# Kernel optimization log

Hardware: AMD Instinct MI355X
Metric: run time of the kernel (lower is better)

## Reference

```python
import math
import jax, jax.numpy as jnp
from jax import lax

D_MODEL = 1024
BATCH = 8
SEQ = 2048
DEPTH = 2

D_S5 = 256
S5_GROUP = 16
S5_GROUPS = D_S5 // S5_GROUP
S5_STATE = 64
D_RG = 256
RG_BLOCKS = 8
RG_BLOCK = D_RG // RG_BLOCKS
RG_CONV = 4
RG_C = 8.0
N_HEADS = 8
N_KV_HEADS = 2
HEAD_DIM = 64
D_ATTN = N_HEADS * HEAD_DIM
KV_DIM = N_KV_HEADS * HEAD_DIM
Q_PER_KV = N_HEADS // N_KV_HEADS
IDX_HEADS = 8
IDX_DIM = 64
TOPK_MAX = 256
Q_BLOCK = 128
D_MIX = D_S5 + D_RG + D_ATTN
ROPE_THETA = 10000.0
D_FF = -(-8 * D_MODEL // (3 * 256)) * 256
D_PLE = 256
ALPHA = (2.0 * DEPTH) ** 0.25
BETA = (8.0 * DEPTH) ** -0.25
LN_EPS = 1e-5
IN_SIZES = (D_S5, D_RG, D_RG, D_ATTN, KV_DIM, KV_DIM, IDX_HEADS * IDX_DIM, IDX_DIM, IDX_HEADS)
N_IN = sum(IN_SIZES)


def _split_points():
    pts, acc = [], 0
    for s in IN_SIZES[:-1]:
        acc += s
        pts.append(acc)
    return pts


def layer_norm(x, g, b):
    xf = x.astype(jnp.float32)
    mu = jnp.mean(xf, axis=-1, keepdims=True)
    var = jnp.mean(jnp.square(xf - mu), axis=-1, keepdims=True)
    return ((xf - mu) * lax.rsqrt(var + LN_EPS) * g + b).astype(x.dtype)


def rope_tables(positions, dim):
    inv = ROPE_THETA ** (-jnp.arange(0, dim, 2, dtype=jnp.float32) / dim)
    ang = positions.astype(jnp.float32)[..., None] * inv
    return jnp.cos(ang)[:, :, None, :], jnp.sin(ang)[:, :, None, :]


def rope(x, cos, sin):
    cos = cos.astype(x.dtype)
    sin = sin.astype(x.dtype)
    x1, x2 = jnp.split(x, 2, axis=-1)
    return jnp.concatenate([x1 * cos - x2 * sin, x2 * cos + x1 * sin], axis=-1)


def _complex_linear_combine(e1, e2):
    a1r, a1i, b1r, b1i = e1
    a2r, a2i, b2r, b2i = e2
    ar = a2r * a1r - a2i * a1i
    ai = a2r * a1i + a2i * a1r
    br = a2r * b1r - a2i * b1i + b2r
    bi = a2r * b1i + a2i * b1r + b2i
    return ar, ai, br, bi


def _real_linear_combine(e1, e2):
    a1, b1 = e1
    a2, b2 = e2
    return a2 * a1, a2 * b1 + b2


def s5_mixer(u, lam_re, lam_im, log_step, b_re, b_im, c_re, c_im, d_skip, w_glu, b_glu):
    bsz, L, _ = u.shape
    uf = u.astype(jnp.float32)
    ug = uf.reshape(bsz, L, S5_GROUPS, S5_GROUP)
    lr = lam_re.astype(jnp.float32)
    li = lam_im.astype(jnp.float32)
    step = jnp.exp(log_step.astype(jnp.float32))[:, None]
    mag = jnp.exp(lr * step)
    ar = mag * jnp.cos(li * step)
    ai = mag * jnp.sin(li * step)
    den = lr * lr + li * li
    nr, ni = ar - 1.0, ai
    cr = (nr * lr + ni * li) / den
    ci = (ni * lr - nr * li) / den
    br = b_re.astype(jnp.float32)
    bi = b_im.astype(jnp.float32)
    bbr = cr[..., None] * br - ci[..., None] * bi
    bbi = cr[..., None] * bi + ci[..., None] * br
    bu_r = jnp.einsum('blgc,gpc->blgp', ug, bbr)
    bu_i = jnp.einsum('blgc,gpc->blgp', ug, bbi)
    a_r = jnp.broadcast_to(ar, bu_r.shape)
    a_i = jnp.broadcast_to(ai, bu_r.shape)
    _, _, xr, xi = lax.associative_scan(_complex_linear_combine, (a_r, a_i, bu_r, bu_i), axis=1)
    y = (jnp.einsum('blgp,gcp->blgc', xr, c_re.astype(jnp.float32))
         - jnp.einsum('blgp,gcp->blgc', xi, c_im.astype(jnp.float32)))
    y = y.reshape(bsz, L, D_S5) + d_skip.astype(jnp.float32) * uf
    y = jax.nn.gelu(y)
    y = y * jax.nn.sigmoid(y @ w_glu.astype(jnp.float32) + b_glu.astype(jnp.float32))
    return y.astype(u.dtype)


def rglru_mixer(xr, gate, conv_w, conv_b, wa, ba, wx, bx, lam):
    bsz, L, _ = xr.shape
    xpad = jnp.pad(xr, ((0, 0), (RG_CONV - 1, 0), (0, 0)))
    xc = conv_b
    for k in range(RG_CONV):
        xc = xc + conv_w[k] * xpad[:, k:k + L]
    xb = xc.reshape(bsz, L, RG_BLOCKS, RG_BLOCK)
    r = jax.nn.sigmoid(jnp.einsum('blhi,hij->blhj', xb, wa).reshape(bsz, L, D_RG) + ba)
    ig = jax.nn.sigmoid(jnp.einsum('blhi,hij->blhj', xb, wx).reshape(bsz, L, D_RG) + bx)
    log_a = -RG_C * r.astype(jnp.float32) * jax.nn.softplus(-lam.astype(jnp.float32))
    a = jnp.exp(log_a)
    mult = jnp.sqrt(-jnp.expm1(2.0 * log_a))
    bvals = mult * (ig * xc).astype(jnp.float32)
    _, h = lax.associative_scan(_real_linear_combine, (a, bvals), axis=1)
    return h.astype(xr.dtype) * jax.nn.gelu(gate)


def dsa_mixer(q, k, v, qi, ki, wi, positions):
    bsz, L, _ = q.shape
    q = q.reshape(bsz, L, N_HEADS, HEAD_DIM)
    k = k.reshape(bsz, L, N_KV_HEADS, HEAD_DIM)
    v = v.reshape(bsz, L, N_KV_HEADS, HEAD_DIM)
    qi = qi.reshape(bsz, L, IDX_HEADS, IDX_DIM)
    cos, sin = rope_tables(positions, HEAD_DIM)
    q = rope(q, cos, sin)
    k = rope(k, cos, sin)
    qi = rope(qi, cos, sin)
    ki = rope(ki[:, :, None, :], cos, sin)[:, :, 0]
    top = min(TOPK_MAX, L // 4)
    nblk = L // Q_BLOCK
    q_b = q.reshape(bsz, nblk, Q_BLOCK, N_KV_HEADS, Q_PER_KV, HEAD_DIM).transpose(1, 0, 2, 3, 4, 5)
    qi_b = qi.reshape(bsz, nblk, Q_BLOCK, IDX_HEADS, IDX_DIM).transpose(1, 0, 2, 3, 4)
    wi_b = wi.reshape(bsz, nblk, Q_BLOCK, IDX_HEADS).transpose(1, 0, 2, 3)
    key_pos = jnp.arange(L)
    idx_scale = (IDX_HEADS * IDX_DIM) ** -0.5
    att_scale = HEAD_DIM ** -0.5

    def block(args):
        blk, qb, qib, wib = args
        t = blk * Q_BLOCK + jnp.arange(Q_BLOCK)
        causal = key_pos[None, :] <= t[:, None]
        rel = jax.nn.relu(jnp.einsum('bthd,bsd->bths', qib, ki).astype(jnp.float32))
        score = jnp.einsum('bths,bth->bts', rel, wib.astype(jnp.float32)) * idx_scale
        score = jnp.where(causal[None], score, -jnp.inf)
        _, idx = lax.top_k(score, top)
        valid = idx <= t[None, :, None]
        k_sel = jax.vmap(lambda kk, ii: kk[ii])(k, idx)
        v_sel = jax.vmap(lambda vv, ii: vv[ii])(v, idx)
        logits = jnp.einsum('btgrd,btkgd->btgrk', qb, k_sel).astype(jnp.float32) * att_scale
        logits = jnp.where(valid[:, :, None, None, :], logits, -jnp.inf)
        probs = jax.nn.softmax(logits, axis=-1).astype(v.dtype)
        o = jnp.einsum('btgrk,btkgd->btgrd', probs, v_sel)
        return o.reshape(bsz, Q_BLOCK, D_ATTN)

    out = lax.map(block, (jnp.arange(nblk), q_b, qi_b, wi_b))
    return out.transpose(1, 0, 2, 3).reshape(bsz, L, D_ATTN)


def setup_inputs(seed: int = 0) -> dict:
    key = jax.random.key(seed)
    ks = iter(jax.random.split(key, 48))
    f32 = jnp.float32

    def nrm(shape, scale):
        return scale * jax.random.normal(next(ks), shape, f32)

    x = nrm((BATCH, SEQ, D_MODEL), 1.0)
    p = nrm((DEPTH, BATCH, SEQ, D_PLE), 1.0)
    offs = jax.random.randint(next(ks), (BATCH, 1), 0, 4096, dtype=jnp.int32)
    positions = (offs + jnp.arange(SEQ, dtype=jnp.int32)[None, :]).astype(jnp.int32)
    ln_emb_g = 1.0 + nrm((D_MODEL,), 0.02)
    ln_emb_b = nrm((D_MODEL,), 0.02)
    w_in = nrm((DEPTH, D_MODEL, N_IN), D_MODEL ** -0.5)
    s5_lam_re = -0.5 + nrm((DEPTH, S5_GROUPS, S5_STATE), 0.01)
    s5_lam_im = math.pi * jnp.arange(S5_STATE, dtype=f32) + nrm((DEPTH, S5_GROUPS, S5_STATE), 0.01)
    s5_log_step = jax.random.uniform(next(ks), (DEPTH, S5_GROUPS), f32, math.log(1e-3), math.log(1e-1))
    s5_b_re = nrm((DEPTH, S5_GROUPS, S5_STATE, S5_GROUP), (2 * S5_GROUP) ** -0.5)
    s5_b_im = nrm((DEPTH, S5_GROUPS, S5_STATE, S5_GROUP), (2 * S5_GROUP) ** -0.5)
    s5_c_re = nrm((DEPTH, S5_GROUPS, S5_GROUP, S5_STATE), S5_STATE ** -0.5)
    s5_c_im = nrm((DEPTH, S5_GROUPS, S5_GROUP, S5_STATE), S5_STATE ** -0.5)
    s5_d = nrm((DEPTH, D_S5), 1.0)
    s5_w_glu = nrm((DEPTH, D_S5, D_S5), D_S5 ** -0.5)
    s5_b_glu = nrm((DEPTH, D_S5), 0.02)
    rg_conv_w = nrm((DEPTH, RG_CONV, D_RG), RG_CONV ** -0.5)
    rg_conv_b = nrm((DEPTH, D_RG), 0.02)
    rg_wa = nrm((DEPTH, RG_BLOCKS, RG_BLOCK, RG_BLOCK), RG_BLOCK ** -0.5)
    rg_ba = nrm((DEPTH, D_RG), 0.02)
    rg_wx = nrm((DEPTH, RG_BLOCKS, RG_BLOCK, RG_BLOCK), RG_BLOCK ** -0.5)
    rg_bx = nrm((DEPTH, D_RG), 0.02)
    a_c = jax.random.uniform(next(ks), (DEPTH, D_RG), f32, 0.9, 0.999)
    a0 = a_c ** (1.0 / RG_C)
    rg_lam = jnp.log(a0) - jnp.log1p(-a0)
    w_out = nrm((DEPTH, D_MIX, D_MODEL), BETA * D_MIX ** -0.5)
    ln1_g = 1.0 + nrm((DEPTH, D_MODEL), 0.02)
    ln1_b = nrm((DEPTH, D_MODEL), 0.02)
    ffn_w_up = nrm((DEPTH, D_MODEL, 2 * D_FF), D_MODEL ** -0.5)
    ffn_w_down = nrm((DEPTH, D_FF, D_MODEL), BETA * D_FF ** -0.5)
    ple_w_gate = nrm((DEPTH, D_MODEL, D_MODEL), D_MODEL ** -0.5)
    ple_w_proj = nrm((DEPTH, D_PLE, D_MODEL), BETA * D_PLE ** -0.5)
    ln2_g = 1.0 + nrm((DEPTH, D_MODEL), 0.02)
    ln2_b = nrm((DEPTH, D_MODEL), 0.02)
    return {
        "x": x, "p": p, "positions": positions,
        "ln_emb_g": ln_emb_g, "ln_emb_b": ln_emb_b, "w_in": w_in,
        "s5_lam_re": s5_lam_re, "s5_lam_im": s5_lam_im, "s5_log_step": s5_log_step,
        "s5_b_re": s5_b_re, "s5_b_im": s5_b_im, "s5_c_re": s5_c_re, "s5_c_im": s5_c_im,
        "s5_d": s5_d, "s5_w_glu": s5_w_glu, "s5_b_glu": s5_b_glu,
        "rg_conv_w": rg_conv_w, "rg_conv_b": rg_conv_b, "rg_wa": rg_wa, "rg_ba": rg_ba,
        "rg_wx": rg_wx, "rg_bx": rg_bx, "rg_lam": rg_lam,
        "w_out": w_out, "ln1_g": ln1_g, "ln1_b": ln1_b,
        "ffn_w_up": ffn_w_up, "ffn_w_down": ffn_w_down,
        "ple_w_gate": ple_w_gate, "ple_w_proj": ple_w_proj,
        "ln2_g": ln2_g, "ln2_b": ln2_b,
    }


def reference(x, p, positions, ln_emb_g, ln_emb_b, w_in,
              s5_lam_re, s5_lam_im, s5_log_step, s5_b_re, s5_b_im, s5_c_re, s5_c_im,
              s5_d, s5_w_glu, s5_b_glu,
              rg_conv_w, rg_conv_b, rg_wa, rg_ba, rg_wx, rg_bx, rg_lam,
              w_out, ln1_g, ln1_b, ffn_w_up, ffn_w_down, ple_w_gate, ple_w_proj,
              ln2_g, ln2_b):
    pts = _split_points()
    h = layer_norm(x, ln_emb_g, ln_emb_b)
    for i in range(DEPTH):
        proj = h @ w_in[i]
        u_s5, x_rg, g_rg, q, k, v, qi, ki, wi = jnp.split(proj, pts, axis=-1)
        y_s5 = s5_mixer(u_s5, s5_lam_re[i], s5_lam_im[i], s5_log_step[i], s5_b_re[i], s5_b_im[i],
                        s5_c_re[i], s5_c_im[i], s5_d[i], s5_w_glu[i], s5_b_glu[i])
        y_rg = rglru_mixer(x_rg, g_rg, rg_conv_w[i], rg_conv_b[i], rg_wa[i], rg_ba[i],
                           rg_wx[i], rg_bx[i], rg_lam[i])
        y_at = dsa_mixer(q, k, v, qi, ki, wi, positions)
        mix = jnp.concatenate([y_s5, y_rg, y_at], axis=-1) @ w_out[i]
        h = layer_norm(ALPHA * h + mix, ln1_g[i], ln1_b[i])
# ... rest of the reference not shown
```

## Files before the change

### kernel.hip

```cpp
#include <hip/hip_runtime.h>
#include <hip/hip_cooperative_groups.h>
#include <cstdio>
#include <cstdint>
namespace cg = cooperative_groups;
namespace pg8 {
#define PG8_LAS __attribute__((address_space(3)))
typedef unsigned short bf16_t;
typedef short bf16x8 __attribute__((ext_vector_type(8)));
typedef float f32x4 __attribute__((ext_vector_type(4)));
typedef unsigned u32x4 __attribute__((ext_vector_type(4)));
constexpr int BM = 256, BK = 64, HALF = 128, HTB = HALF * BK * 2  , STAGE_BYTES = 8 * HTB, NXCD = 8, WGM = 8;

__host__ __device__ __forceinline__ int lds_byte(int r, int c) { const int st = (r >> 4) * 2 + (c >> 5), rr = r & 15, cc = c & 31, ob = rr * 64 + cc * 2; return st * 1024 + (ob ^ (((ob >> 9) & 1) << 5)); }
__host__ __device__ __forceinline__ void stage_rc(int b, int& R, int& C) { const int st = b / 1024, sb = b % 1024, swz = sb ^ (((sb >> 9) & 1) << 5); R = (st >> 1) * 16 + swz / 64; C = (st & 1) * 32 + (swz % 64) / 2; }
__host__ __device__ __forceinline__ int perm32(int rho) { const int n = rho >> 4, i = rho & 15; return 8 * (i >> 2) + 4 * n + (i & 3); }

struct Unit { int pm, pn; };
struct Gemm { const bf16_t* A; const bf16_t* Bt; int M, N, K; };

struct StaticOrder {
    int nM, nN, nwg, G, c;
    __host__ __device__ void init(int M, int N, int G_, int c_) { nM = M / BM; nN = N / BM; nwg = nM * nN; G = G_; c = c_; }
    __host__ __device__ bool next(int i, Unit& u) const {
        const long L = (long)i * G + c; if (L >= nwg) return false;
// ... 486 lines not shown
    int lane = c.lane; asm volatile("" : "+v"(lane));
    const int w = c.wave, fr = lane & 15, fq = lane >> 4;
    {
        const int cs = chunk & 31; const f32x2_t* sp = (const f32x2_t*)(c.ws + WS_S5S) + (size_t)(chunk - cs) * 1024;
#pragma unroll
        for (int s = 0; s < 2; ++s) { const int gp = (2 * w + s) * 64 + lane; const f32x4 lm = ((const f32x4*)(tb + TAB_LAM))[gp]; float xr = 0.f, xi = 0.f;
            for (int k = 0; k < cs; ++k) { const f32x2_t sv = sp[(size_t)k * 1024 + gp]; const float nr = lm[2] * xr - lm[3] * xi + sv[0], ni = lm[2] * xi + lm[3] * xr + sv[1]; xr = nr; xi = ni; }
            S.xr[s] = xr; S.xi[s] = xi; }
    }
    const unsigned char* cmp = tb + TAB_CM + ((size_t)((2 * w) * 16 + fr) * 128 + 8 * fq) * 2;
    const float* dsk = INF_(13, float) + L * 256;
    float dk[2]; dk[0] = dsk[(2 * w) * 16 + fr]; dk[1] = dsk[(2 * w + 1) * 16 + fr];
    __syncthreads();
    LAS unsigned char* xs = c.lds + S5_XS + w * 8192;
#pragma unroll 1
    for (int sb = 0; sb < 4; ++sb) {
#pragma unroll 1
        for (int tt = 0; tt < 16; ++tt) {
            s5_step(c, S, sb * 16 + tt);
#pragma unroll
            for (int s = 0; s < 2; ++s) *(LAS unsigned*)(xs + (tt * 2 + s) * 256 + lane * 4) = pkbf(S.xr[s], S.xi[s]);
        }
#pragma unroll
        for (int s = 0; s < 2; ++s) {
            f32x4 acc = {0.f, 0.f, 0.f, 0.f};
#pragma unroll
            for (int ks = 0; ks < 4; ++ks) { const bf16x8 af = *(const LAS bf16x8*)(xs + (fr * 2 + s) * 256 + (32 * ks + 8 * fq) * 2);
                const bf16x8 cmf = *(const bf16x8*)(cmp + s * 4096 + ks * 64);
                acc = __builtin_amdgcn_mfma_f32_16x16x32_bf16(af, cmf, acc, 0, 0, 0); }
            const int g = 2 * w + s;
#pragma unroll
            for (int i = 0; i < 4; ++i) { const int t = sb * 16 + 4 * fq + i; const float uv = bf2f(*(const LAS unsigned short*)(c.lds + t * 512 + (g * 16 + fr) * 2));
                const float y = gelu_tanh(acc[i] + dk[s] * uv);
                *(LAS unsigned short*)(c.lds + S5_YP + (t * S5_YP_STRIDE + g * 16 + fr) * 2) = (unsigned short)(pkbf(y, 0.f) & 0xffffu); }
        }
    }
    __syncthreads();
    {
        const bf16_t* GT = (const bf16_t*)(c.ws + WS_W + (size_t)L * W_LAYER + OW_GLU);
        f32x4 z[4][2];
#pragma unroll
        for (int tb_ = 0; tb_ < 4; ++tb_) { z[tb_][0] = (f32x4){0.f, 0.f, 0.f, 0.f}; z[tb_][1] = (f32x4){0.f, 0.f, 0.f, 0.f}; }
#pragma unroll 1
        for (int ks = 0; ks < 8; ++ks) {
            bf16x8 bfr[2];
#pragma unroll
            for (int nt = 0; nt < 2; ++nt) bfr[nt] = *(const bf16x8*)(GT + (size_t)(32 * w + 16 * nt + fr) * 256 + 32 * ks + 8 * fq);
#pragma unroll
            for (int tb_ = 0; tb_ < 4; ++tb_) { const bf16x8 af = *(const LAS bf16x8*)(c.lds + S5_YP + ((16 * tb_ + fr) * S5_YP_STRIDE + 32 * ks + 8 * fq) * 2);
#pragma unroll
                for (int nt = 0; nt < 2; ++nt) z[tb_][nt] = __builtin_amdgcn_mfma_f32_16x16x32_bf16(af, bfr[nt], z[tb_][nt], 0, 0, 0); }
        }
        const float* bg = INF_(15, float) + L * 256; bf16_t* Y = (bf16_t*)(c.ws + WS_Y);
#pragma unroll
        for (int nt = 0; nt < 2; ++nt) { const int n = 32 * w + 16 * nt + fr; const float bgn = bg[n];
#pragma unroll
            for (int tb_ = 0; tb_ < 4; ++tb_)
#pragma unroll
                for (int i = 0; i < 4; ++i) { const int t = 16 * tb_ + 4 * fq + i; const float yp = bf2f(*(const LAS unsigned short*)(c.lds + S5_YP + (t * S5_YP_STRIDE + n) * 2));
                    Y[(size_t)(chunk * 64 + t) * D + n] = (bf16_t)(pkbf(yp * sigmoidf_(z[tb_][nt][i] + bgn), 0.f) & 0xffffu); } }
    }
    __syncthreads();
}

__device__ __forceinline__ void rg_pass1_unit(const Ctx& c, int L, int u) {
    int tid_ = c.tid; asm volatile("" : "+v"(tid_));
    const int j = tid_ & 255, half = tid_ >> 8, m0 = u * 64, tl0 = half * 32;
    const float* X = (const float*)(c.ws + WS_XRG);
    const float* cw = INF_(16, float) + L * 1024; const float cb = INF_(17, float)[L * 256 + j];
    const float w0 = cw[j], w1 = cw[256 + j], w2 = cw[512 + j], w3 = cw[768 + j];
    LAS float* xc = (LAS float*)c.lds;
    {
        const int mm = m0 + tl0; const bool seq_start = ((mm & 2047) == 0);
        float x0 = seq_start ? 0.f : X[(size_t)(mm - 3) * 256 + j], x1 = seq_start ? 0.f : X[(size_t)(mm - 2) * 256 + j], x2 = seq_start ? 0.f : X[(size_t)(mm - 1) * 256 + j];
        for (int t = 0; t < 32; ++t) { const float x3 = X[(size_t)(mm + t) * 256 + j]; xc[(tl0 + t) * 256 + j] = cb + w0 * x0 + w1 * x1 + w2 * x2 + w3 * x3; x0 = x1; x1 = x2; x2 = x3; }
    }
    const int hb = j >> 5, jj = j & 31;
    float wa[32], wx[32];
    { const float* WA = INF_(18, float) + (size_t)L * 8192 + hb * 1024; const float* WX = INF_(20, float) + (size_t)L * 8192 + hb * 1024;
#pragma unroll
      for (int i = 0; i < 32; ++i) { wa[i] = WA[i * 32 + jj]; wx[i] = WX[i * 32 + jj]; } }
    const float ba = INF_(19, float)[L * 256 + j], bx = INF_(21, float)[L * 256 + j];
    const float sp = ((const float*)(c.ws + WS_TAB + (size_t)L * TAB_LAYER + TAB_SP))[j];
    float* RA = (float*)(c.ws + WS_RA); float* RB = (float*)(c.ws + WS_RB);
    __syncthreads();
    for (int t = 0; t < 32; ++t) { const int tl = tl0 + t; float ra = ba, rx = bx;
#pragma unroll
        for (int i4 = 0; i4 < 8; ++i4) { const f32x4 xv = *(const LAS f32x4*)(xc + tl * 256 + hb * 32 + 4 * i4);
#pragma unroll
            for (int q = 0; q < 4; ++q) { ra = fmaf(xv[q], wa[4 * i4 + q], ra); rx = fmaf(xv[q], wx[4 * i4 + q], rx); } }
        const float r = sigmoidf_(ra), ig = sigmoidf_(rx), xcv = xc[tl * 256 + j];
        const float log_a = -8.0f * r * sp, a = expf(log_a), mult = sqrtf(-expm1f(2.0f * log_a));
        RA[(size_t)(m0 + tl) * 256 + j] = a; RB[(size_t)(m0 + tl) * 256 + j] = mult * (ig * xcv); }
    __syncthreads();
}
__device__ __forceinline__ void rg_scan_unit(const Ctx& c, int u) {
    int tid_ = c.tid; asm volatile("" : "+v"(tid_));
    const int b = u >> 3, hb = u & 7, jj = tid_ & 31, seg = tid_ >> 5, j = hb * 32 + jj;
    const float* RA = (const float*)(c.ws + WS_RA) + (size_t)(b * 2048 + seg * 128) * 256 + j; const float* RB = (const float*)(c.ws + WS_RB) + (size_t)(b * 2048 + seg * 128) * 256 + j;
    float A = 1.f, Hh = 0.f;
#pragma unroll 8
    for (int t = 0; t < 128; ++t) { const float a = RA[(size_t)t * 256], bv = RB[(size_t)t * 256]; Hh = fmaf(a, Hh, bv); A *= a; }
    LAS float* ex = (LAS float*)c.lds;
    ex[(seg * 32 + jj) * 2] = A; ex[(seg * 32 + jj) * 2 + 1] = Hh;
    __syncthreads();
    float h = 0.f;
    for (int s = 0; s < seg; ++s) h = fmaf(ex[(s * 32 + jj) * 2], h, ex[(s * 32 + jj) * 2 + 1]);
    const bf16_t* G = (const bf16_t*)(c.ws + WS_GRG) + (size_t)(b * 2048 + seg * 128) * 256 + j; bf16_t* Y = (bf16_t*)(c.ws + WS_Y) + (size_t)(b * 2048 + seg * 128) * D + 256 + j;
#pragma unroll 8
    for (int t = 0; t < 128; ++t) { const float a = RA[(size_t)t * 256], bv = RB[(size_t)t * 256]; h = fmaf(a, h, bv);
        Y[(size_t)t * D] = (bf16_t)(pkbf(h * gelu_tanh(bf2f(G[(size_t)t * 256])), 0.f) & 0xffffu); }
    __syncthreads();
}

constexpr int IDX_STRIDE = 2064;
static_assert(16 * IDX_STRIDE * 4 <= LDS_BYTES, "indexer lds");
template <int NR>
__device__ __forceinline__ void select_row(const LAS float* row, int nk, int lane, unsigned* selrow) {
    float v[NR];
#pragma unroll
    for (int r = 0; r < NR; ++r) { const int idx = 64 * r + lane; v[r] = idx < nk ? row[idx] : -INFINITY; }
    float mx = -INFINITY, mn = INFINITY;
#pragma unroll
    for (int r = 0; r < NR; ++r) { mx = fmaxf(mx, v[r]); mn = fminf(mn, v[r] == -INFINITY ? INFINITY : v[r]); }
    mx = wave_max(mx); mn = wave_min(mn);
    float lo = mn, hi = mx, thr = 0.f; bool tie = false; int cgt = 0;
    {
        int ch = 0;
#pragma unroll
        for (int r = 0; r < NR; ++r) ch += (v[r] >= hi) ? 1 : 0;
        ch = wave_sum_i(ch);
        if (ch >= 256) { tie = true; lo = hi; cgt = 0; }
        else {
            cgt = ch;
            for (;;) {
                const float mid = lo + 0.5f * (hi - lo);
                if (!(mid > lo) || !(mid < hi)) { tie = true; break; }
                int cm = 0;
#pragma unroll
                for (int r = 0; r < NR; ++r) cm += (v[r] >= mid) ? 1 : 0;
                cm = wave_sum_i(cm);
                if (cm == 256) { thr = mid; break; }
                if (cm > 256) lo = mid; else { hi = mid; cgt = cm; }
            }
        }
    }
    unsigned long long mine = 0ull;
    if (!tie) {
#pragma unroll
        for (int r = 0; r < NR; ++r) { const unsigned long long mk = __ballot(v[r] >= thr); if (lane == r) mine = mk; }
    } else {
        int need = 256 - cgt, base = 0;
#pragma unroll
        for (int r = 0; r < NR; ++r) { const unsigned long long tm = __ballot(v[r] == lo); const int rank = base + __builtin_popcountll(tm & ((1ull << lane) - 1ull));
            const unsigned long long mk = __ballot(v[r] > lo || (v[r] == lo && rank < need)); base += __builtin_popcountll(tm); if (lane == r) mine = mk; }
    }
    if (lane < 32) *(unsigned long long*)(selrow + 2 * lane) = mine;
}
__device__ __forceinline__ void idx_unit(const Ctx& c, int b, int qt) {
    int lane = c.lane; asm volatile("" : "+v"(lane));
    const int w = c.wave, fr = lane & 15, fq = lane >> 4, t0 = 16 * qt, nkb = qt + 1, nk = t0 + 16;
    const size_t mb = (size_t)b * 2048;
    const bf16_t* QI = (const bf16_t*)(c.ws + WS_QI); const bf16_t* KI = (const bf16_t*)(c.ws + WS_KI); const float* WI = (const float*)(c.ws + WS_WI);
    bf16x8 af[4][2][2]; float wt[4][8];
#pragma unroll
    for (int G = 0; G < 4; ++G) {
#pragma unroll
        for (int hl = 0; hl < 2; ++hl)
#pragma unroll
            for (int ks = 0; ks < 2; ++ks) af[G][hl][ks] = *(const bf16x8*)(QI + (mb + t0 + 4 * G + (fr >> 2)) * 512 + 64 * (4 * hl + (fr & 3)) + 32 * ks + 8 * fq);
#pragma unroll
        for (int h = 0; h < 8; ++h) wt[G][h] = WI[(mb + t0 + 4 * G + fq) * 8 + h] * IDX_SCALE;
    }
    LAS float* sc = (LAS float*)c.lds;
    for (int kb = w; kb < nkb; kb += 8) {
        bf16x8 bfr[2];
#pragma unroll
        for (int ks = 0; ks < 2; ++ks) bfr[ks] = *(const bf16x8*)(KI + (mb + 16 * kb + fr) * 64 + 32 * ks + 8 * fq);
        const int key = 16 * kb + fr;
#pragma unroll
        for (int G = 0; G < 4; ++G) {
            f32x4 lo = {0.f, 0.f, 0.f, 0.f}, hi = {0.f, 0.f, 0.f, 0.f};
            lo = __builtin_amdgcn_mfma_f32_16x16x32_bf16(af[G][0][0], bfr[0], lo, 0, 0, 0); lo = __builtin_amdgcn_mfma_f32_16x16x32_bf16(af[G][0][1], bfr[1], lo, 0, 0, 0);
            hi = __builtin_amdgcn_mfma_f32_16x16x32_bf16(af[G][1][0], bfr[0], hi, 0, 0, 0); hi = __builtin_amdgcn_mfma_f32_16x16x32_bf16(af[G][1][1], bfr[1], hi, 0, 0, 0);
            float s = 0.f;
#pragma unroll
            for (int i = 0; i < 4; ++i) { s = fmaf(fmaxf(lo[i], 0.f), wt[G][i], s); s = fmaf(fmaxf(hi[i], 0.f), wt[G][4 + i], s); }
            const int q = 4 * G + fq;
            if (key > t0 + q) s = -INFINITY;
            sc[q * IDX_STRIDE + key] = s;
        }
    }
    __syncthreads();
    unsigned* SEL = (unsigned*)(c.ws + WS_SEL);
    const int nr = (nk + 63) >> 6;
#pragma unroll
    for (int qq = 0; qq < 2; ++qq) { const int q = 2 * w + qq; unsigned* selrow = SEL + (mb + t0 + q) * 64; const LAS float* row = sc + q * IDX_STRIDE;
        if (nr <= 8) select_row<8>(row, nk, lane, selrow); else if (nr <= 16) select_row<16>(row, nk, lane, selrow);
        else if (nr <= 24) select_row<24>(row, nk, lane, selrow); else select_row<32>(row, nk, lane, selrow); }
    __syncthreads();
}
__device__ __forceinline__ void maskfill_unit(const Ctx& c, int b, int qt) {
#pragma unroll
    for (int qq = 0; qq < 2; ++qq) { const int t = 16 * qt + 2 * c.wave + qq; unsigned* selrow = (unsigned*)(c.ws + WS_SEL) + ((size_t)b * 2048 + t) * 64;
        if (c.lane < 32) { const int k0 = 64 * c.lane; unsigned long long mk = 0ull; if (k0 + 63 <= t) mk = ~0ull; else if (k0 <= t) mk = (1ull << (t - k0 + 1)) - 1ull;
            *(unsigned long long*)(selrow + 2 * c.lane) = mk; } }
}

__device__ __forceinline__ void attn_unit(const Ctx& c, int b, int g, int qb) {
    int lane = c.lane; asm volatile("" : "+v"(lane));
    const int w = c.wave, r32 = lane & 31, hh = lane >> 5, head = 4 * g + (w & 3), tq0 = 64 * qb + 32 * (w >> 2), tq = tq0 + r32;
    const size_t mb = (size_t)b * 2048;
    const bf16_t* Q = (const bf16_t*)(c.ws + WS_Q); const bf16_t* KB = (const bf16_t*)(c.ws + WS_KB); const bf16_t* VT = (const bf16_t*)(c.ws + WS_VT) + (size_t)(b * 2 + g) * 64 * 2048;
    const unsigned* SEL = (const unsigned*)(c.ws + WS_SEL) + (mb + tq) * 64;
    bf16x8 qf[4];
#pragma unroll
    for (int ks = 0; ks < 4; ++ks) qf[ks] = *(const bf16x8*)(Q + (mb + tq) * 512 + 64 * head + 16 * ks + 8 * hh);
    f32x16 o0 = {}, o1 = {}; float mrun = -1e30f, lrun = 0.f;
    const int ntiles = (tq0 >> 5) + 1;
    for (int kt = 0; kt < ntiles; ++kt) {
        f32x16 s = {};
#pragma unroll
        for (int ks = 0; ks < 4; ++ks) { const bf16x8 kf = *(const bf16x8*)(KB + (mb + 32 * kt + r32) * 128 + 64 * g + 16 * ks + 8 * hh);
            s = __builtin_amdgcn_mfma_f32_32x32x16_bf16(kf, qf[ks], s, 0, 0, 0); }
        const unsigned mw = SEL[kt];
        float rmax = -INFINITY;
#pragma unroll
        for (int i = 0; i < 16; ++i) { const int kl = (i & 3) + 8 * (i >> 2) + 4 * hh; if (!((mw >> kl) & 1u)) s[i] = -INFINITY; rmax = fmaxf(rmax, s[i]); }
        rmax = xhalf_max(rmax);
        const float mnew = fmaxf(mrun, rmax), alpha = exp2f(mrun - mnew);
        float rs = 0.f; float p[16];
#pragma unroll
        for (int i = 0; i < 16; ++i) { p[i] = exp2f(s[i] - mnew); rs += p[i]; }
        rs = xhalf_sum(rs);
        lrun = lrun * alpha + rs; mrun = mnew;
#pragma unroll
        for (int i = 0; i < 16; ++i) { o0[i] *= alpha; o1[i] *= alpha; }
#pragma unroll
        for (int sN = 0; sN < 2; ++sN) {
            bf16x8 pf;
            { const unsigned a0 = pkbf(p[8 * sN + 0], p[8 * sN + 1]), a1 = pkbf(p[8 * sN + 2], p[8 * sN + 3]), a2 = pkbf(p[8 * sN + 4], p[8 * sN + 5]), a3 = pkbf(p[8 * sN + 6], p[8 * sN + 7]);
              const u32x4 pw = {a0, a1, a2, a3}; pf = __builtin_bit_cast(bf16x8, pw); }
#pragma unroll
            for (int dt = 0; dt < 2; ++dt) {
                const bf16_t* vp = VT + (size_t)(32 * dt + r32) * 2048 + 32 * kt + 16 * sN + 4 * hh;
                const u32x2 va = *(const u32x2*)vp, vb = *(const u32x2*)(vp + 8);
                const u32x4 vw = {va[0], va[1], vb[0], vb[1]}; const bf16x8 vf = __builtin_bit_cast(bf16x8, vw);
                if (dt == 0) o0 = __builtin_amdgcn_mfma_f32_32x32x16_bf16(vf, pf, o0, 0, 0, 0); else o1 = __builtin_amdgcn_mfma_f32_32x32x16_bf16(vf, pf, o1, 0, 0, 0);
            }
        }
    }
    const float rl = 1.0f / lrun;
    bf16_t* Y = (bf16_t*)(c.ws + WS_Y) + (mb + tq) * D + 512 + 64 * head;
#pragma unroll
    for (int i4 = 0; i4 < 4; ++i4) { const int d = 8 * i4 + 4 * hh;
        *(u32x2*)(Y + d) = (u32x2){pkbf(o0[4 * i4] * rl, o0[4 * i4 + 1] * rl), pkbf(o0[4 * i4 + 2] * rl, o0[4 * i4 + 3] * rl)};
        *(u32x2*)(Y + 32 + d) = (u32x2){pkbf(o1[4 * i4] * rl, o1[4 * i4 + 1] * rl), pkbf(o1[4 * i4 + 2] * rl, o1[4 * i4 + 3] * rl)}; }
}

template <class Epi>
__device__ __forceinline__ void run_gemm(const Ctx& c, const bf16_t* A, const bf16_t* Bt, int N, int K, const Epi& E) {
    asm volatile("" : "+s"(K));
    pg8::Gemm g{A, Bt, M, N, K}; pg8::StaticOrder S; S.init(M, N, c.G, c.bid);
    pg8::gemm_phase<Epi, pg8::StaticOrder, true, true>(c.lds, g, S, E);
}

#ifndef DIS
#define DIS 0
#endif
template <int S>
__device__ __forceinline__ void run_stage(const Ctx& c, int L) {
    if constexpr ((DIS >> S) & 1) return;
    unsigned char* ws = c.ws; unsigned char* wl = ws + WS_W + (size_t)L * W_LAYER; float* H = c.a->out; bf16_t* HN = (bf16_t*)(ws + WS_HN);
    if constexpr (S == 10) { prologue(c); }
    if constexpr (S == 0) {
        EpiProj E{(bf16_t*)(ws + WS_U), (bf16_t*)(ws + WS_GRG), (bf16_t*)(ws + WS_Q), (bf16_t*)(ws + WS_KB), (bf16_t*)(ws + WS_VT), (bf16_t*)(ws + WS_QI), (bf16_t*)(ws + WS_KI),
                  (float*)(ws + WS_XRG), (float*)(ws + WS_WI), (const float*)(ws + WS_ROPE)};
        run_gemm(c, HN, (const bf16_t*)(wl + OW_IN), N_INP, D, E);
    }
    if constexpr (S == 1) {
        for (int u = c.bid; u < 1536; u += c.G) {
            if (u < 896) idx_unit(c, u & 7, 127 - (u >> 3));
            else if (u < 1024) maskfill_unit(c, (u - 896) & 7, (u - 896) >> 3);
            else if (u < 1280) s5_pass1_unit(c, L, u - 1024);
            else rg_pass1_unit(c, L, u - 1280);
        }
    }
    if constexpr (S == 2) {
        for (int u = c.bid; u < 832; u += c.G) {
            if (u < 512) { const int r = u >> 4, inner = u & 15; attn_unit(c, inner >> 1, inner & 1, u < 256 ? 31 - r : r - 16); }
            else if (u < 768) s5_pass2_unit(c, L, u - 512);
            else rg_scan_unit(c, u - 768);
        }
    }
    if constexpr (S == 3) { EpiResid E{H}; run_gemm(c, (const bf16_t*)(ws + WS_Y), (const bf16_t*)(wl + OW_OUT), D, D, E); }
    if constexpr (S == 4) ln_pass(c, H, INF_(24, float) + L * D, INF_(25, float) + L * D, HN);
    if constexpr (S == 5) { EpiStoreBf16 E{(bf16_t*)(ws + WS_Y), D}; run_gemm(c, (const bf16_t*)(ws + WS_PB) + (size_t)L * M * 256, (const bf16_t*)(wl + OW_PPROJ), D, 256, E); }
    if constexpr (S == 6) { EpiSwiglu E{(bf16_t*)(ws + WS_ACT)}; run_gemm(c, HN, (const bf16_t*)(wl + OW_UP), NUP, D, E); }
    if constexpr (S == 7) { EpiPle E{(bf16_t*)(ws + WS_Y)}; run_gemm(c, HN, (const bf16_t*)(wl + OW_GATE), D, D, E); }
    if constexpr (S == 8) { EpiDown E{H, (const bf16_t*)(ws + WS_Y)}; run_gemm(c, (const bf16_t*)(ws + WS_ACT), (const bf16_t*)(wl + OW_DOWN), D, DFF, E); }
    if constexpr (S == 9) ln_pass(c, H, INF_(30, float) + L * D, INF_(31, float) + L * D, HN);
}
constexpr int N_GROUPS = 1 + 8 * DEPTH;
#define MK_CTX() Ctx c; c.lds = (LAS unsigned char*)lds_raw; c.ldsg = lds_raw; \
        { unsigned long long kp = (unsigned long long)__builtin_amdgcn_kernarg_segment_ptr(); asm volatile("" : "+s"(kp)); c.a = (KArgs)kp; } \
        c.ws = c.a->ws; { int t = threadIdx.x; asm volatile("" : "+v"(t)); c.tid = t; } \
        c.lane = c.tid & 63; c.wave = __builtin_amdgcn_readfirstlane(c.tid >> 6); c.bid = blockIdx.x; c.G = gridDim.x;
#define MK_GROUP(k, body) do { if (lo <= (k) && (k) < hi) { { MK_CTX(); body; } if ((k) + 1 < hi) grid.sync(); } } while (0)
__global__ void __launch_bounds__(NTHREADS, 2) fwd_kernel(Args args) {
    extern __shared__ __attribute__((aligned(16))) unsigned char lds_raw[];
    cg::grid_group grid = cg::this_grid();
    const int lo = args.ph_lo, hi = args.ph_hi;
    MK_GROUP(0, run_stage<10>(c, 0));
#pragma unroll
    for (int L = 0; L < DEPTH; ++L) {
        const int k0 = 1 + 8 * L;
        MK_GROUP(k0 + 0, run_stage<0>(c, L));
        MK_GROUP(k0 + 1, run_stage<1>(c, L));
        MK_GROUP(k0 + 2, run_stage<2>(c, L));
        MK_GROUP(k0 + 3, run_stage<3>(c, L));
        MK_GROUP(k0 + 4, run_stage<4>(c, L));
        MK_GROUP(k0 + 5, run_stage<5>(c, L); run_stage<6>(c, L));
        MK_GROUP(k0 + 6, run_stage<7>(c, L); run_stage<8>(c, L));
        MK_GROUP(k0 + 7, run_stage<9>(c, L));
    }
}
#ifndef MK_PER_PHASE
#define MK_PER_PHASE 0
#endif
extern "C" void kernel_launch(void* const* d_in, const int* in_sizes, int n_in, void* d_out, int out_size, void* d_ws, size_t ws_size, hipStream_t stream) {
    static int grid = 0;
    if (grid == 0) {
        if (n_in != 32 || out_size != M * D || ws_size < WS_END) { fprintf(stderr, "kernel_launch: unexpected shapes (n_in %d out %d ws %zu)\n", n_in, out_size, ws_size); grid = -1; return; }
        int dev = 0, cus = 0, per_cu = 0;
        (void)hipGetDevice(&dev); (void)hipDeviceGetAttribute(&cus, hipDeviceAttributeMultiprocessorCount, dev);
        (void)hipFuncSetAttribute((const void*)fwd_kernel, hipFuncAttributeMaxDynamicSharedMemorySize, LDS_BYTES);
        (void)hipOccupancyMaxActiveBlocksPerMultiprocessor(&per_cu, (const void*)fwd_kernel, NTHREADS, LDS_BYTES);
        if (per_cu < 1) { fprintf(stderr, "kernel_launch: occupancy query says %d blocks/CU\n", per_cu); }
        (void)hipGetLastError();
        grid = cus;
    }
    if (grid < 0) return;
    Args a{};
    for (int i = 0; i < 32; ++i) a.in[i] = d_in[i];
    a.out = (float*)d_out; a.ws = (unsigned char*)d_ws;
#if MK_PER_PHASE
    for (int ph = 0; ph < N_GROUPS; ++ph) { a.ph_lo = ph; a.ph_hi = ph + 1; hipLaunchKernelGGL(fwd_kernel, dim3(grid), dim3(NTHREADS), LDS_BYTES, stream, a); }
#else
    a.ph_lo = 0; a.ph_hi = N_GROUPS;
    void* kargs[] = {&a};
    hipError_t e = hipLaunchCooperativeKernel((const void*)fwd_kernel, dim3(grid), dim3(NTHREADS), kargs, LDS_BYTES, stream);
    if (e != hipSuccess) fprintf(stderr, "cooperative launch failed: %s (grid %d)\n", hipGetErrorString(e), grid);
#endif
}
```

Baseline: 2.743 ms.

## Replace cooperative grid.sync with hierarchical per-XCD atomic barrier

Every grid-wide barrier after the first is replaced by a custom two-level barrier. Blocks first count arrivals on a per-XCD counter, then one leader per XCD joins a top-level counter, with generation counters, sleep-based spinning and a timeout escape. The aim is to cut the cost of the 16 grid.sync calls, which all go through one shared global counter. It adds a memset of 1 MiB of workspace before each launch and risks memory-ordering or timeout errors in the hand-written atomics.

Measured after the change: 2.431 ms. 1.13x faster.

```diff
diff --git a/kernel.hip b/kernel.hip
--- a/kernel.hip
+++ b/kernel.hip
@@ -812,15 +812,92 @@
     if constexpr (S == 9) ln_pass(c, H, INF_(30, float) + L * D, INF_(31, float) + L * D, HN);
 }
 constexpr int N_GROUPS = 1 + 8 * DEPTH;
+#define GAS __attribute__((address_space(1)))
+constexpr size_t WS_CTL = 0, CTL_ZERO_BYTES = 1 * MiB;
+constexpr int CW_BAR = 4096;
+constexpr int MISC_OFF = 143360;
+static_assert(MISC_OFF + 64 <= LDS_BYTES && 16 * IDX_STRIDE * 4 <= MISC_OFF, "lds map");
+#define XB_TMO      128
+#define XB_XCNT(j)  (256  + 64 * (j))
+#define XB_XSUB(j)  (1280 + 64 * (j))
+#define XB_XGEN(j)  (2304 + 64 * (j))
+#define XB_TOP      3328
+#define XB_TOPGEN   3392
+#define XCD_BAR_WORDS 3456
+#define XB_SPIN_CAP (1u << 18)
+
+__device__ __forceinline__ unsigned xb_ld(unsigned* p)              { return __hip_atomic_load(p, __ATOMIC_RELAXED, __HIP_MEMORY_SCOPE_AGENT); }
+__device__ __forceinline__ unsigned xb_add(unsigned* p, unsigned v) { return __hip_atomic_fetch_add(p, v, __ATOMIC_RELAXED, __HIP_MEMORY_SCOPE_AGENT); }
+__device__ __forceinline__ unsigned xb_xcc_id() { return (unsigned)__builtin_amdgcn_s_getreg((3 << 11) | 20) & 0xFu; }
+#define XB_SPIN(cond, bar) do { unsigned _sp = 0; while (cond) { __builtin_amdgcn_s_sleep(1); \
+    if ((++_sp & 255u) == 0u) { if (xb_ld(&(bar)[XB_TMO])) break; if (_sp > XB_SPIN_CAP) { atomicAdd(&(bar)[XB_TMO], 1u); break; } } } } while (0)
+
+struct XcdBarrier {
+    unsigned* bar; unsigned x;
+    volatile LAS unsigned* st;
+};
+
+__device__ __forceinline__ XcdBarrier xcd_barrier_post(unsigned* bar, volatile LAS unsigned* st) {
+    XcdBarrier b; b.bar = bar; b.x = xb_xcc_id(); b.st = st;
+    if (threadIdx.x == 0) (void)xb_add(&bar[XB_XCNT(b.x)], 1u);
+    return b;
+}
+__device__ __forceinline__ void xcd_barrier_complete(unsigned* bar, unsigned x, unsigned& nloc, unsigned& nx) {
+    const unsigned G = gridDim.x * gridDim.y * gridDim.z;
+    unsigned sum, cnt, mine, sp = 0u;
+    for (;;) {
+        sum = 0u; cnt = 0u; mine = 0u;
+#pragma unroll
+        for (unsigned j = 0; j < 16; ++j) { const unsigned c = xb_ld(&bar[XB_XCNT(j)]); sum += c; cnt += (c > 0u) ? 1u : 0u; mine = (j == x) ? c : mine; }
+        if (sum == G) break;
+        __builtin_amdgcn_s_sleep(1);
+        if ((++sp & 255u) == 0u) { if (xb_ld(&bar[XB_TMO])) break; if (sp > XB_SPIN_CAP) { atomicAdd(&bar[XB_TMO], 1u); break; } }
+    }
+    nloc = mine > 0u ? mine : 1u; nx = cnt > 0u ? cnt : 1u;
+}
+
+__device__ __forceinline__ void xcd_barrier(const XcdBarrier& b) {
+    asm volatile("s_waitcnt vmcnt(0)" ::: "memory");
+    __syncthreads();
+    if (threadIdx.x == 0) {
+        unsigned* bar = b.bar;
+        __builtin_amdgcn_s_waitcnt(0);
+        unsigned nloc = b.st[0], nx = b.st[1];
+        if (nloc == 0u) { xcd_barrier_complete(bar, b.x, nloc, nx); b.st[0] = nloc; b.st[1] = nx; }
+        const unsigned old = xb_add(&bar[XB_XSUB(b.x)], 1u);
+        const unsigned gen = old / nloc;
+        if (old + 1u == (gen + 1u) * nloc) {
+            __builtin_amdgcn_fence(__ATOMIC_RELEASE, "agent");
+            asm volatile("s_waitcnt vmcnt(0)" ::: "memory");
+            const unsigned og = xb_add(&bar[XB_TOP], 1u);
+            const unsigned tg = og / nx;
+            if (og + 1u == (tg + 1u) * nx) xb_add(&bar[XB_TOPGEN], 1u);
+            else XB_SPIN(xb_ld(&bar[XB_TOPGEN]) == tg, bar);
+            __builtin_amdgcn_fence(__ATOMIC_ACQUIRE, "agent");
+            xb_add(&bar[XB_XGEN(b.x)], 1u);
+            asm volatile("s_waitcnt vmcnt(0)" ::: "memory");
+        } else {
+            XB_SPIN(xb_ld(&bar[XB_XGEN(b.x)]) == gen, bar);
+            __builtin_amdgcn_fence(__ATOMIC_ACQUIRE, "agent");
+            asm volatile("s_waitcnt vmcnt(0)" ::: "memory");
+        }
+    }
+    __syncthreads();
+}
+
 #define MK_CTX() Ctx c; c.lds = (LAS unsigned char*)lds_raw; c.ldsg = lds_raw; \
         { unsigned long long kp = (unsigned long long)__builtin_amdgcn_kernarg_segment_ptr(); asm volatile("" : "+s"(kp)); c.a = (KArgs)kp; } \
         c.ws = c.a->ws; { int t = threadIdx.x; asm volatile("" : "+v"(t)); c.tid = t; } \
         c.lane = c.tid & 63; c.wave = __builtin_amdgcn_readfirstlane(c.tid >> 6); c.bid = blockIdx.x; c.G = gridDim.x;
-#define MK_GROUP(k, body) do { if (lo <= (k) && (k) < hi) { { MK_CTX(); body; } if ((k) + 1 < hi) grid.sync(); } } while (0)
+#define MK_GROUP(k, body) do { if (lo <= (k) && (k) < hi) { { MK_CTX(); body; } if ((k) + 1 < hi) { if ((k) == 0) grid.sync(); else xcd_barrier(bar); } } } while (0)
 __global__ void __launch_bounds__(NTHREADS, 2) fwd_kernel(Args args) {
     extern __shared__ __attribute__((aligned(16))) unsigned char lds_raw[];
     cg::grid_group grid = cg::this_grid();
     const int lo = args.ph_lo, hi = args.ph_hi;
+    if (threadIdx.x < 16) ((LAS unsigned*)(lds_raw + MISC_OFF))[threadIdx.x] = 0u;
+    __syncthreads();
+    XcdBarrier bar; bar.bar = nullptr; bar.x = 0; bar.st = nullptr;
+    if (hi - lo > 1) bar = xcd_barrier_post((unsigned*)(args.ws + WS_CTL) + CW_BAR, (volatile LAS unsigned*)((LAS unsigned char*)lds_raw + MISC_OFF));
     MK_GROUP(0, run_stage<10>(c, 0));
 #pragma unroll
     for (int L = 0; L < DEPTH; ++L) {
@@ -858,6 +935,7 @@
     for (int ph = 0; ph < N_GROUPS; ++ph) { a.ph_lo = ph; a.ph_hi = ph + 1; hipLaunchKernelGGL(fwd_kernel, dim3(grid), dim3(NTHREADS), LDS_BYTES, stream, a); }
 #else
     a.ph_lo = 0; a.ph_hi = N_GROUPS;
+    if (hipMemsetAsync((char*)d_ws + WS_CTL, 0, CTL_ZERO_BYTES, stream) != hipSuccess) { fprintf(stderr, "kernel_launch: memset failed\n"); return; }
     void* kargs[] = {&a};
     hipError_t e = hipLaunchCooperativeKernel((const void*)fwd_kernel, dim3(grid), dim3(NTHREADS), kargs, LDS_BYTES, stream);
     if (e != hipSuccess) fprintf(stderr, "cooperative launch failed: %s (grid %d)\n", hipGetErrorString(e), grid);
```
